# Performance work log

Measured on AMD Instinct MI355X. Metric: run time of the kernel, lower is better.

## Reference

```python
"""Hybrid autoregressive decoder trunk of DEPTH post-norm (DeepNorm) layers.
Even layers: one combined input projection whose columns are split into
  [retention q | k | v | gate | pooling input]; mixer A = chunkwise multi-scale
  retention (4 heads), mixer B = causal multi-scale pooling (4 channel groups,
  windows 2/4/8/16); outputs concatenated -> one output projection.
Odd layers: mixer C = sliding-window (128) grouped-query attention with learned
  per-head sinks and ALiBi distance penalties, computed in banded 128-blocks.
Every layer: x <- LN(alpha*x + mixer(x)); x <- LN(alpha*x + ConvGLU-FFN(x)).
Input x: (BATCH, SEQ, D_MODEL) float32. Output: (BATCH, SEQ, D_MODEL).
"""
import jax
import jax.numpy as jnp
from jax import lax

D_MODEL = 2048
BATCH = 4
SEQ = 4096
DEPTH = 4

RET_HEAD_DIM = 256
RET_HEADS = (D_MODEL // 2) // RET_HEAD_DIM
RET_WIDTH = RET_HEADS * RET_HEAD_DIM
RET_CHUNK = 128
POOL_WINDOWS = (2, 4, 8, 16)
POOL_WIDTH = D_MODEL - RET_WIDTH
POOL_GROUP = POOL_WIDTH // len(POOL_WINDOWS)
EVEN_IN = 4 * RET_WIDTH + POOL_WIDTH
ATTN_HEAD_DIM = 64
ATTN_Q_HEADS = D_MODEL // ATTN_HEAD_DIM
ATTN_KV_HEADS = ATTN_Q_HEADS // 8
ATTN_GROUP = ATTN_Q_HEADS // ATTN_KV_HEADS
ATTN_Q_WIDTH = ATTN_Q_HEADS * ATTN_HEAD_DIM
ATTN_KV_WIDTH = ATTN_KV_HEADS * ATTN_HEAD_DIM
ODD_IN = ATTN_Q_WIDTH + 2 * ATTN_KV_WIDTH
WINDOW = 128
ATTN_BLOCK = 128
D_FF = 5632
CONV_WIDTH = 3
N_EVEN = (DEPTH + 1) // 2
N_ODD = DEPTH // 2
DEEPNORM_ALPHA = (2 * DEPTH) ** 0.25
DEEPNORM_BETA = (8 * DEPTH) ** -0.25
LN_EPS = 1e-5


def layer_norm(x, g, b):
    xf = x.astype(jnp.float32)
    mu = jnp.mean(xf, axis=-1, keepdims=True)
    var = jnp.mean(jnp.square(xf - mu), axis=-1, keepdims=True)
    return ((xf - mu) * lax.rsqrt(var + LN_EPS) * g + b).astype(x.dtype)


def head_norm(y):
    mu = jnp.mean(y, axis=-1, keepdims=True)
    var = jnp.mean(jnp.square(y - mu), axis=-1, keepdims=True)
    return (y - mu) * lax.rsqrt(var + LN_EPS)


def retention_chunkwise(q, k, v):
    B, S, H, dk = q.shape
    C = RET_CHUNK
    N = S // C
    log_gamma = jnp.log1p(-(2.0 ** (-5.0 - jnp.arange(H, dtype=jnp.float32))))
    qc = q.reshape(B, N, C, H, dk)
    kc = (k * dk ** -0.5).reshape(B, N, C, H, dk)
    vc = v.reshape(B, N, C, H, v.shape[-1])
    pos = jnp.arange(C, dtype=jnp.float32)
    diff = pos[:, None] - pos[None, :]
    decay_in = jnp.where(diff[None] >= 0,
                         jnp.exp(log_gamma[:, None, None] * jnp.maximum(diff, 0.0)[None]), 0.0)
    scores = jnp.einsum('bnihd,bnjhd->bnhij', qc, kc) * decay_in
    inner = jnp.einsum('bnhij,bnjhe->bnihe', scores, vc)
    zeta = jnp.exp(log_gamma[:, None] * (C - 1.0 - pos)[None, :])
    kv = jnp.einsum('bnjhd,hj,bnjhe->bnhde', kc, zeta, vc)
    chunk_decay = jnp.exp(log_gamma * C)[:, None, None]

    def step(state, kv_n):
        return state * chunk_decay + kv_n, state

    init = jnp.zeros((B, H, dk, vc.shape[-1]), jnp.float32)
    _, prev = lax.scan(step, init, jnp.moveaxis(kv, 1, 0))
    prev = jnp.moveaxis(prev, 0, 1)
    xi = jnp.exp(log_gamma[:, None] * (pos + 1.0)[None, :])
    cross = jnp.einsum('bnihd,bnhde,hi->bnihe', qc, prev, xi)
    return (inner + cross).reshape(B, S, H, vc.shape[-1])


def multiscale_pool(u, pool_w, pool_scale):
    B, S, _ = u.shape
    uf = u.astype(jnp.float32)
    cs = jnp.cumsum(uf, axis=1)
    t = jnp.arange(S)
    outs = []
    for gi, w in enumerate(POOL_WINDOWS):
        lo, hi = gi * POOL_GROUP, (gi + 1) * POOL_GROUP
        csg = cs[..., lo:hi]
        lagged = jnp.pad(csg, ((0, 0), (w, 0), (0, 0)))[:, :S]
        count = jnp.minimum(t + 1, w).astype(jnp.float32)[None, :, None]
        pooled = (csg - lagged) / count - uf[..., lo:hi]
        outs.append(pooled @ pool_w[gi].astype(jnp.float32))
    return (jnp.concatenate(outs, axis=-1) * pool_scale.astype(jnp.float32)).astype(u.dtype)


def retention_pool_mixer(x, w_in, pool_w, pool_scale, w_out):
    B, S, _ = x.shape
    h = x @ w_in
    q, k, v, g, u = jnp.split(h, [RET_WIDTH, 2 * RET_WIDTH, 3 * RET_WIDTH, 4 * RET_WIDTH], axis=-1)
    heads = lambda a: a.astype(jnp.float32).reshape(B, S, RET_HEADS, RET_HEAD_DIM)
    y = head_norm(retention_chunkwise(heads(q), heads(k), heads(v))).reshape(B, S, RET_WIDTH)
    y_ret = (jax.nn.silu(g.astype(jnp.float32)) * y).astype(x.dtype)
    y_pool = multiscale_pool(u, pool_w, pool_scale)
    return jnp.concatenate([y_ret, y_pool], axis=-1) @ w_out


def alibi_slopes(n):
    start = 2.0 ** (-8.0 / n)
    return start ** jnp.arange(1, n + 1, dtype=jnp.float32)


def with_prev_block(a):
    pad = [(0, 0), (1, 0)] + [(0, 0)] * (a.ndim - 2)
    prev = jnp.pad(a[:, :-1], pad)
    return jnp.concatenate([prev, a], axis=2)


def swa_sink_attention(x, w_qkv, b_qkv, sinks, w_out):
    B, S, _ = x.shape
    L = ATTN_BLOCK
    NB = S // L
    h = x @ w_qkv + b_qkv
    q, k, v = jnp.split(h, [ATTN_Q_WIDTH, ATTN_Q_WIDTH + ATTN_KV_WIDTH], axis=-1)
    q = q.reshape(B, NB, L, ATTN_KV_HEADS, ATTN_GROUP, ATTN_HEAD_DIM)
    kb = with_prev_block(k.reshape(B, NB, L, ATTN_KV_HEADS, ATTN_HEAD_DIM))
    vb = with_prev_block(v.reshape(B, NB, L, ATTN_KV_HEADS, ATTN_HEAD_DIM))
    scores = jnp.einsum('bnikgd,bnjkd->bnkgij', q, kb).astype(jnp.float32) * ATTN_HEAD_DIM ** -0.5
    i = jnp.arange(L)
    j = jnp.arange(2 * L)
    delta = L + i[:, None] - j[None, :]
    s_pos = jnp.arange(NB)[:, None] * L - L + j[None, :]
    valid = (delta >= 0)[None] & (delta < WINDOW)[None] & (s_pos >= 0)[:, None, :]
    slopes = alibi_slopes(ATTN_Q_HEADS).reshape(ATTN_KV_HEADS, ATTN_GROUP)
    bias = -slopes[:, :, None, None] * delta.astype(jnp.float32)
    scores = jnp.where(valid[None, :, None, None], scores + bias[None, None], -jnp.inf)
    sink = sinks.astype(jnp.float32).reshape(ATTN_KV_HEADS, ATTN_GROUP)[None, None, :, :, None, None]
    m = jnp.maximum(jnp.max(scores, axis=-1, keepdims=True), sink)
    p = jnp.exp(scores - m)
    probs = p / (jnp.sum(p, axis=-1, keepdims=True) + jnp.exp(sink - m))
    o = jnp.einsum('bnkgij,bnjkd->bnikgd', probs.astype(vb.dtype), vb)
    return o.reshape(B, S, ATTN_Q_WIDTH) @ w_out


def conv_glu_ffn(x, w_in, conv_w, conv_b, w_out):
    S = x.shape[1]
    h = x @ w_in
    hp = jnp.pad(h, ((0, 0), (CONV_WIDTH - 1, 0), (0, 0)))
    hc = conv_b + hp[:, 0:S] * conv_w[0]
    for kk in range(1, CONV_WIDTH):
        hc = hc + hp[:, kk:kk + S] * conv_w[kk]
    gate, val = jnp.split(hc, 2, axis=-1)
    return (jax.nn.gelu(gate, approximate=False) * val) @ w_out


def setup_inputs(seed: int = 0) -> dict:
    key = jax.random.key(seed)
    ks = jax.random.split(key, 16)

    def nrm(k, shape, scale):
        return jax.random.normal(k, shape, jnp.float32) * scale

    return {
        'x': nrm(ks[0], (BATCH, SEQ, D_MODEL), 1.0),
        'ln_gain': 1.0 + nrm(ks[1], (DEPTH, 2, D_MODEL), 0.02),
        'ln_bias': nrm(ks[2], (DEPTH, 2, D_MODEL), 0.02),
        'even_w_in': nrm(ks[3], (N_EVEN, D_MODEL, EVEN_IN), D_MODEL ** -0.5),
        'pool_w': nrm(ks[4], (N_EVEN, len(POOL_WINDOWS), POOL_GROUP, POOL_GROUP), POOL_GROUP ** -0.5),
        'pool_scale': 1.0 + nrm(ks[5], (N_EVEN, POOL_WIDTH), 0.1),
        'even_w_out': nrm(ks[6], (N_EVEN, D_MODEL, D_MODEL), DEEPNORM_BETA * D_MODEL ** -0.5),
        'attn_w_qkv': nrm(ks[7], (N_ODD, D_MODEL, ODD_IN), D_MODEL ** -0.5),
        'attn_b_qkv': nrm(ks[8], (N_ODD, ODD_IN), 0.02),
        'attn_sinks': nrm(ks[9], (N_ODD, ATTN_Q_HEADS), 0.5),
        'attn_w_out': nrm(ks[10], (N_ODD, ATTN_Q_WIDTH, D_MODEL), DEEPNORM_BETA * ATTN_Q_WIDTH ** -0.5),
        'ffn_w_in': nrm(ks[11], (DEPTH, D_MODEL, 2 * D_FF), D_MODEL ** -0.5),
        'ffn_conv_w': nrm(ks[12], (DEPTH, CONV_WIDTH, 2 * D_FF), CONV_WIDTH ** -0.5),
        'ffn_conv_b': nrm(ks[13], (DEPTH, 2 * D_FF), 0.02),
        'ffn_w_out': nrm(ks[14], (DEPTH, D_FF, D_MODEL), DEEPNORM_BETA * D_FF ** -0.5),
    }


def reference(x, ln_gain, ln_bias, even_w_in, pool_w, pool_scale, even_w_out,
              attn_w_qkv, attn_b_qkv, attn_sinks, attn_w_out,
              ffn_w_in, ffn_conv_w, ffn_conv_b, ffn_w_out):
    for layer in range(DEPTH):
        li = layer // 2
        if layer % 2 == 0:
            mix = retention_pool_mixer(x, even_w_in[li], pool_w[li], pool_scale[li], even_w_out[li])
        else:
            mix = swa_sink_attention(x, attn_w_qkv[li], attn_b_qkv[li], attn_sinks[li], attn_w_out[li])
        x = layer_norm(DEEPNORM_ALPHA * x + mix, ln_gain[layer, 0], ln_bias[layer, 0])
        ffn = conv_glu_ffn(x, ffn_w_in[layer], ffn_conv_w[layer], ffn_conv_b[layer], ffn_w_out[layer])
        x = layer_norm(DEEPNORM_ALPHA * x + ffn, ln_gain[layer, 1], ln_bias[layer, 1])
    return x
```

## Files before the change

### kernel.hip

```cpp
#include <hip/hip_runtime.h>
#include <hip/hip_cooperative_groups.h>
#include <cstdio>
#include <cstdint>
namespace cg = cooperative_groups;
#ifndef EXP_REP_P0
#define EXP_REP_P0 1
#endif
#ifndef EXP_REP_RET
#define EXP_REP_RET 1
#endif
#ifndef EXP_REP_F1
#define EXP_REP_F1 1
#endif
#ifndef EXP_REP_INP
#define EXP_REP_INP 1
#endif
#ifndef EXP_REP_ATT
#define EXP_REP_ATT 1
#endif

#define LAS __attribute__((address_space(3)))
typedef unsigned short bf16_t;
typedef short bf16x8 __attribute__((ext_vector_type(8)));
typedef short s16x4 __attribute__((ext_vector_type(4)));
// ... 87 lines not shown
        f32x4 bv[2][2], sv[2][2];
#pragma unroll
        for (int bj = 0; bj < 2; ++bj)
#pragma unroll
            for (int n = 0; n < 2; ++n) { bv[bj][n] = bias ? *(const f32x4*)(bias + bcol0 + bj * HALF + 4 * n) : (f32x4){0.f, 0.f, 0.f, 0.f};
                                          sv[bj][n] = scale ? *(const f32x4*)(scale + bcol0 + bj * HALF + 4 * n) : (f32x4){1.f, 1.f, 1.f, 1.f}; }
#pragma unroll
        for (int ai = 0; ai < 2; ++ai)
#pragma unroll
            for (int m = 0; m < 4; ++m) { bf16_t* rowp = O + (size_t)(row0 + ai * HALF + m * 16) * ldc + col0;
#pragma unroll
                for (int bj = 0; bj < 2; ++bj) { f32x4 v0 = (acc[ai][bj][m][0] + bv[bj][0]) * sv[bj][0], v1 = (acc[ai][bj][m][1] + bv[bj][1]) * sv[bj][1];
                    u32x4 w; w.x = pk2(v0[0], v0[1]); w.y = pk2(v0[2], v0[3]); w.z = pk2(v1[0], v1[1]); w.w = pk2(v1[2], v1[3]);
                    *(u32x4*)(rowp + bj * HALF) = w; } }
    }
};
struct EpiRes {
    static constexpr bool PERM = false;
    const float* X; float* Y;
    __device__ __forceinline__ void operator()(f32x4 (&acc)[2][2][4][2], const Unit& u, int wr, int wc, int fr, int fq, int wid, int lane) const {
        const int row0 = u.pm * BM + wr * 64 + fr, col0 = u.pn * BM + wc * 32 + 4 * fq;
#pragma unroll
        for (int ai = 0; ai < 2; ++ai)
#pragma unroll
            for (int m = 0; m < 4; ++m) { const size_t off = (size_t)(row0 + ai * HALF + m * 16) * D + col0;
#pragma unroll
                for (int bj = 0; bj < 2; ++bj)
#pragma unroll
                    for (int n = 0; n < 2; ++n) { const f32x4 xv = *(const f32x4*)(X + off + bj * HALF + n * 16); *(f32x4*)(Y + off + bj * HALF + n * 16) = xv * ALPHA + acc[ai][bj][m][n]; }
                asm volatile("" ::: "memory"); }
    }
};

__device__ __forceinline__ float dpp_ror1(float v) { return __int_as_float(__builtin_amdgcn_update_dpp(0, __float_as_int(v), 0x121, 0xf, 0xf, false)); }
__device__ __forceinline__ float dpp_ror2(float v) { return __int_as_float(__builtin_amdgcn_update_dpp(0, __float_as_int(v), 0x122, 0xf, 0xf, false)); }
struct EpiConvGlu {
    static constexpr bool PERM = true;
    bf16_t* ACT; float* HALO; const float* cw; const float* cb; LAS float* xbuf;
    __device__ __forceinline__ void operator()(f32x4 (&acc)[2][2][4][2], const Unit& u, int wr, int wc, int fr, int fq, int wid, int lane) const {
        const int cl = 32 * wc + 8 * fq;
        if (fr >= 14) {
#pragma unroll
            for (int ai = 0; ai < 2; ++ai)
#pragma unroll
                for (int bj = 0; bj < 2; ++bj)
#pragma unroll
                    for (int n = 0; n < 2; ++n) *(LAS f32x4*)(xbuf + ((((ai * 2 + wr) * 2 + bj) * 2 + (fr - 14)) * 128 + cl + 4 * n)) = acc[ai][bj][3][n];
        }
        if (wr == 0 && fr < 2) {
#pragma unroll
            for (int bj = 0; bj < 2; ++bj)
#pragma unroll
                for (int n = 0; n < 2; ++n) *(f32x4*)(HALO + (size_t)(u.pm * 4 + fr) * FF2 + u.pn * 256 + bj * 128 + cl + 4 * n) = acc[0][bj][0][n];
        }
        if (wr == 1 && fr >= 14) {
#pragma unroll
            for (int bj = 0; bj < 2; ++bj)
#pragma unroll
                for (int n = 0; n < 2; ++n) *(f32x4*)(HALO + (size_t)(u.pm * 4 + fr - 12) * FF2 + u.pn * 256 + bj * 128 + cl + 4 * n) = acc[1][bj][3][n];
        }
        asm volatile("s_waitcnt lgkmcnt(0)" ::: "memory"); __builtin_amdgcn_s_barrier(); asm volatile("" ::: "memory");
        const int row0 = u.pm * BM + wr * 64 + fr;
#pragma unroll
        for (int n = 0; n < 2; ++n) {
            const int ch = u.pn * 128 + cl + 4 * n;
            f32x4 w[2][3], bb[2];
#pragma unroll
            for (int bj = 0; bj < 2; ++bj) { bb[bj] = *(const f32x4*)(cb + bj * FF + ch);
#pragma unroll
                for (int k = 0; k < 3; ++k) w[bj][k] = *(const f32x4*)(cw + (size_t)k * FF2 + bj * FF + ch); }
#pragma unroll
            for (int ai = 0; ai < 2; ++ai)
#pragma unroll
                for (int m = 0; m < 4; ++m) {
                    f32x4 cv[2];
#pragma unroll
                    for (int bj = 0; bj < 2; ++bj) {
                        const f32x4 cur = acc[ai][bj][m][n]; f32x4 p1, p2;
                        if (m > 0) { const f32x4 pb = acc[ai][bj][m > 0 ? m - 1 : 0][n];
#pragma unroll
                            for (int j = 0; j < 4; ++j) { const float a1 = dpp_ror1(cur[j]), a2 = dpp_ror2(cur[j]), b1 = dpp_ror1(pb[j]), b2 = dpp_ror2(pb[j]); p1[j] = fr >= 1 ? a1 : b1; p2[j] = fr >= 2 ? a2 : b2; }
                        } else {
                            f32x4 x1 = (f32x4){0.f, 0.f, 0.f, 0.f}, x2 = x1;
                            if (wr == 1 || ai == 1) { const int sai = (wr == 1) ? ai : 0, swr = (wr == 1) ? 0 : 1; const LAS float* xp = xbuf + (((sai * 2 + swr) * 2 + bj) * 2) * 128 + cl + 4 * n;
                                x1 = *(const LAS f32x4*)(xp + 128); x2 = *(const LAS f32x4*)(xp + (fr & 1) * 128); }
#pragma unroll
                            for (int j = 0; j < 4; ++j) { const float a1 = dpp_ror1(cur[j]), a2 = dpp_ror2(cur[j]); p1[j] = fr >= 1 ? a1 : x1[j]; p2[j] = fr >= 2 ? a2 : x2[j]; }
                        }
                        cv[bj] = bb[bj] + w[bj][0] * p2 + w[bj][1] * p1 + w[bj][2] * cur;
                    }
                    const f32x2 g0 = gelu_pk((f32x2){cv[0][0], cv[0][1]}), g1 = gelu_pk((f32x2){cv[0][2], cv[0][3]});
                    u32x2 o; o.x = pk2(g0.x * cv[1][0], g0.y * cv[1][1]); o.y = pk2(g1.x * cv[1][2], g1.y * cv[1][3]);
                    *(u32x2*)(ACT + (size_t)(row0 + ai * HALF + m * 16) * FF + ch) = o;
                }
        }
    }
};

struct PanelOrder {
    int c;
    __device__ bool next(int i, Unit& u) const { if (i >= 2) return false; const int x = c & 7, j = c >> 3; u.pm = 32 * i + 4 * x + (j & 3); u.pn = j >> 2; return true; }
};
struct EpiResLn {
    static constexpr bool PERM = false;
    const float* X; float* XF; bf16_t* XB; const float* g; const float* b; unsigned long long* slots; unsigned* cnt; LAS unsigned char* tl;
    __device__ __forceinline__ void operator()(f32x4 (&acc)[2][2][4][2], const Unit& u, int wr, int wc, int fr, int fq, int wid, int lane) const {
        LAS f32x2* P = (LAS f32x2*)tl; LAS f32x2* S = (LAS f32x2*)(tl + 8192);
        const int row0 = u.pm * BM + wr * 64 + fr, col0 = u.pn * BM + wc * 32 + 4 * fq;
#pragma unroll
        for (int ai = 0; ai < 2; ++ai)
#pragma unroll
            for (int m = 0; m < 4; ++m) { const size_t off = (size_t)(row0 + ai * HALF + m * 16) * D + col0;
#pragma unroll
                for (int bj = 0; bj < 2; ++bj)
#pragma unroll
                    for (int n = 0; n < 2; ++n) { f32x4 xv;
                        if (X) xv = *(const f32x4*)(X + off + bj * HALF + n * 16);
                        else { const u32x2 xw = *(const u32x2*)(XB + off + bj * HALF + n * 16); xv = (f32x4){bflo(xw.x), bfhi(xw.x), bflo(xw.y), bfhi(xw.y)}; }
                        acc[ai][bj][m][n] = xv * ALPHA + acc[ai][bj][m][n]; }
                asm volatile("" : "+v"(acc[ai][0][m][0]), "+v"(acc[ai][0][m][1]), "+v"(acc[ai][1][m][0]), "+v"(acc[ai][1][m][1]));
                float s = 0.f;
#pragma unroll
                for (int bj = 0; bj < 2; ++bj)
#pragma unroll
                    for (int n = 0; n < 2; ++n) { const f32x4 x = acc[ai][bj][m][n]; s += (x[0] + x[1]) + (x[2] + x[3]); }
                s += __shfl_xor(s, 16); s += __shfl_xor(s, 32);
                const float mw = s * (1.0f / 64.0f); float q = 0.f;
#pragma unroll
// ... 222 lines not shown
    constexpr int T0 = 2 * I_EIN, T1 = T0 + 2 * I_SQ, T2 = T1 + 8 * I_PW, T3 = T2 + 2 * I_QKV, T4 = T3 + 2 * I_SQ, T5 = T4 + 4 * I_F1, T6 = T5 + 4 * I_F2;
    for (int it = gw; it < T6; it += NGW) {
        if (it < T0) { const int li = it / I_EIN, r = it - li * I_EIN; p0_item(a.in[3] + (size_t)li * D * EIN, D, EIN, (bf16_t*)(ws + WS_EIN) + (size_t)li * EIN * D, 0, false, scr, r, F.lane); }
        else if (it < T1) { const int x = it - T0, li = x / I_SQ, r = x - li * I_SQ; p0_item(a.in[6] + (size_t)li * D * D, D, D, (bf16_t*)(ws + WS_EOUT) + (size_t)li * D * D, 0, false, scr, r, F.lane); }
        else if (it < T2) { const int x = it - T1, lg = x / I_PW, r = x - lg * I_PW, li = lg >> 2, g = lg & 3; p0_item(a.in[4] + (size_t)lg * 65536, 256, 256, (bf16_t*)(ws + WS_POOLW) + (size_t)li * 1024 * 256, g * 256, false, scr, r, F.lane); }
        else if (it < T3) { const int x = it - T2, li = x / I_QKV, r = x - li * I_QKV; p0_item(a.in[7] + (size_t)li * D * OIN, D, OIN, (bf16_t*)(ws + WS_QKVW) + (size_t)li * OIN * D, 0, false, scr, r, F.lane); }
        else if (it < T4) { const int x = it - T3, li = x / I_SQ, r = x - li * I_SQ; p0_item(a.in[10] + (size_t)li * D * D, D, D, (bf16_t*)(ws + WS_AOUT) + (size_t)li * D * D, 0, false, scr, r, F.lane); }
        else if (it < T5) { const int x = it - T4, l = x / I_F1, r = x - l * I_F1; p0_item(a.in[11] + (size_t)l * D * FF2, D, FF2, (bf16_t*)(ws + WS_F1) + (size_t)l * FF2 * D, 0, true, scr, r, F.lane); }
        else { const int x = it - T5, l = x / I_F2, r = x - l * I_F2; p0_item(a.in[14] + (size_t)l * FF * D, FF, D, (bf16_t*)(ws + WS_F2) + (size_t)l * D * FF, 0, false, scr, r, F.lane); }
    }
    const f32x4* x4 = (const f32x4*)a.in[0]; u32x2* xb = (u32x2*)(ws + WS_XB);
    for (size_t i = (size_t)F.bid * 512 + F.tid; i < (size_t)M * D / 4; i += (size_t)F.G * 512) { const f32x4 v = x4[i]; u32x2 o; o.x = pk2(v[0], v[1]); o.y = pk2(v[2], v[3]); xb[i] = o; }
}

__device__ __forceinline__ void ln_phase(const Frame& F0, const float* Y, const float* g, const float* b, float* XF, bf16_t* XB) {
    const Frame F = relaunder(F0);
    const int gw = F.bid * 8 + F.wave, NGW = F.G * 8;
    for (int row = gw; row < M; row += NGW) {
        const f32x4* yr = (const f32x4*)(Y + (size_t)row * D) + F.lane;
        f32x4 v[8]; float s = 0.f;
#pragma unroll
        for (int j = 0; j < 8; ++j) { v[j] = yr[64 * j]; s += (v[j][0] + v[j][1]) + (v[j][2] + v[j][3]); }
        const float mean = wave_sum(s) * (1.f / D); float s2 = 0.f;
#pragma unroll
        for (int j = 0; j < 8; ++j) { v[j] = v[j] - mean; s2 += (v[j][0] * v[j][0] + v[j][1] * v[j][1]) + (v[j][2] * v[j][2] + v[j][3] * v[j][3]); }
        const float rstd = 1.0f / sqrtf(wave_sum(s2) * (1.f / D) + LN_EPS);
        f32x4* xo = (f32x4*)(XF + (size_t)row * D) + F.lane; u32x2* bo = (u32x2*)(XB + (size_t)row * D) + F.lane;
#pragma unroll
        for (int j = 0; j < 8; ++j) { const f32x4 gg = ((const f32x4*)g)[F.lane + 64 * j], bb = ((const f32x4*)b)[F.lane + 64 * j];
            const f32x4 o = v[j] * rstd * gg + bb; xo[64 * j] = o; u32x2 w; w.x = pk2(o[0], o[1]); w.y = pk2(o[2], o[3]); bo[64 * j] = w; }
    }
}

__device__ __forceinline__ void conv_fixup_phase(const Frame& F0, const float* HALO, const float* cw, const float* cb, bf16_t* ACT) {
    const Frame F = relaunder(F0);
    constexpr int NCQ = FF / 4;
    for (int it = F.bid * 512 + F.tid; it < 64 * NCQ; it += F.G * 512) {
        const int pm = it / NCQ, cq = it - pm * NCQ; if ((pm & 15) == 0) continue;
        const int c = cq * 4, col = (c >> 7) * 256 + (c & 127);
        f32x4 cv[2][2];
#pragma unroll
        for (int bj = 0; bj < 2; ++bj) {
            const float* hp = HALO + (size_t)(pm * 4) * FF2 + col + bj * 128;
            const f32x4 hm2 = *(const f32x4*)(hp - 2 * FF2), hm1 = *(const f32x4*)(hp - FF2), h0 = *(const f32x4*)hp, h1 = *(const f32x4*)(hp + FF2);
            const f32x4 w0 = *(const f32x4*)(cw + bj * FF + c), w1 = *(const f32x4*)(cw + (size_t)FF2 + bj * FF + c), w2 = *(const f32x4*)(cw + (size_t)2 * FF2 + bj * FF + c), b = *(const f32x4*)(cb + bj * FF + c);
            cv[bj][0] = b + w0 * hm2 + w1 * hm1 + w2 * h0; cv[bj][1] = b + w0 * hm1 + w1 * h0 + w2 * h1;
        }
#pragma unroll
        for (int rr = 0; rr < 2; ++rr) { const f32x2 g0 = gelu_pk((f32x2){cv[0][rr][0], cv[0][rr][1]}), g1 = gelu_pk((f32x2){cv[0][rr][2], cv[0][rr][3]});
            u32x2 o; o.x = pk2(g0.x * cv[1][rr][0], g0.y * cv[1][rr][1]); o.y = pk2(g1.x * cv[1][rr][2], g1.y * cv[1][rr][3]);
            *(u32x2*)(ACT + (size_t)(pm * 256 + rr) * FF + c) = o; }
    }
}

__device__ __forceinline__ void attn_phase(const Frame& F0, const bf16_t* QKV, const float* sinks, bf16_t* MIX) {
    const Frame F = relaunder(F0);
    constexpr int RS = 144;
    LAS unsigned char* Kt = F.lds; LAS unsigned char* Vt = F.lds + 256 * RS;
    const int lane = F.lane, r = lane & 15, g4 = lane >> 4, qq = r >> 2, pp = r & 3;
    for (int u = F.bid; u < 512; u += F.G) {
        const int kvh = u & 3, n = (u >> 2) & 31, b = u >> 7, tok0 = b * SEQ + n * 128;
        for (int c = F.tid; c < 256 * 8; c += 512) { const int row = c >> 3, ch = c & 7; const bool valid = (n > 0) || (row >= 128);
            u32x4 kv = (u32x4){0u, 0u, 0u, 0u}, vv = kv;
            if (valid) { const bf16_t* src = QKV + (size_t)(tok0 - 128 + row) * OIN + 2048 + kvh * 64 + ch * 8; kv = *(const u32x4*)src; vv = *(const u32x4*)(src + 256); }
            *(LAS u32x4*)(Kt + row * RS + ch * 16) = kv; *(LAS u32x4*)(Vt + row * RS + ch * 16) = vv; }
        __syncthreads();
        const int head = kvh * 8 + F.wave;
        const float slope2 = __builtin_amdgcn_exp2f(-0.25f * (float)(head + 1)) * LOG2E, sink2 = sinks[head] * LOG2E;
        for (int rb = 0; rb < 8; ++rb) {
            const bf16_t* qp = QKV + (size_t)(tok0 + 16 * rb + r) * OIN + head * 64 + 8 * g4;
            const bf16x8 q0 = *(const bf16x8*)qp, q1 = *(const bf16x8*)(qp + 32);
            f32x4 s[9];
#pragma unroll
            for (int tt = 0; tt < 9; ++tt) { const LAS unsigned char* kp = Kt + (16 * (rb + tt) + r) * RS + 16 * g4;
                f32x4 acc = (f32x4){0.f, 0.f, 0.f, 0.f};
                acc = mfma16(*(const LAS bf16x8*)kp, q0, acc); acc = mfma16(*(const LAS bf16x8*)(kp + 64), q1, acc); s[tt] = acc; }
            const int i = 16 * rb + r; float mx = -INFINITY;
#pragma unroll
            for (int tt = 0; tt < 9; ++tt)
#pragma unroll
                for (int jj = 0; jj < 4; ++jj) { const int j = 16 * (rb + tt) + 4 * g4 + jj, delta = 128 + i - j; const bool valid = (delta >= 0) && (delta < 128) && ((n > 0) || (j >= 128));
                    const float v = s[tt][jj] * (0.125f * LOG2E) - slope2 * (float)delta; s[tt][jj] = valid ? v : -INFINITY; mx = fmaxf(mx, s[tt][jj]); }
            mx = fmaxf(mx, __shfl_xor(mx, 16)); mx = fmaxf(mx, __shfl_xor(mx, 32)); mx = fmaxf(mx, sink2);
            float sum = 0.f;
#pragma unroll
            for (int tt = 0; tt < 9; ++tt)
#pragma unroll
                for (int jj = 0; jj < 4; ++jj) { const float p = __builtin_amdgcn_exp2f(s[tt][jj] - mx); s[tt][jj] = p; sum += p; }
            sum += __shfl_xor(sum, 16); sum += __shfl_xor(sum, 32);
            const float inv = 1.0f / (sum + __builtin_amdgcn_exp2f(sink2 - mx));
            u32x2 P[10];
#pragma unroll
            for (int tt = 0; tt < 9; ++tt) { P[tt].x = pk2(s[tt][0] * inv, s[tt][1] * inv); P[tt].y = pk2(s[tt][2] * inv, s[tt][3] * inv); }
            P[9] = (u32x2){0u, 0u};
            f32x4 o[4];
#pragma unroll
            for (int te = 0; te < 4; ++te) o[te] = (f32x4){0.f, 0.f, 0.f, 0.f};
#pragma unroll
            for (int pr = 0; pr < 5; ++pr) { const int t0 = 2 * pr, t1 = (pr < 4) ? 2 * pr + 1 : 2 * pr;
                const u32x4 bw = (u32x4){P[t0].x, P[t0].y, P[2 * pr + 1].x, P[2 * pr + 1].y}; const bf16x8 bfrag = __builtin_bit_cast(bf16x8, bw);
                const LAS unsigned char* v0 = Vt + (16 * (rb + t0) + 4 * g4 + qq) * RS + 8 * pp; const LAS unsigned char* v1 = Vt + (16 * (rb + t1) + 4 * g4 + qq) * RS + 8 * pp;
#pragma unroll
                for (int te = 0; te < 4; ++te) o[te] = mfma16(cat8(vtr(v0 + 32 * te), vtr(v1 + 32 * te)), bfrag, o[te]); }
            bf16_t* op = MIX + (size_t)(tok0 + i) * D + head * 64 + 4 * g4;
#pragma unroll
            for (int te = 0; te < 4; ++te) { u32x2 w; w.x = pk2(o[te][0], o[te][1]); w.y = pk2(o[te][2], o[te][3]); *(u32x2*)(op + 16 * te) = w; }
        }
        __syncthreads();
    }
}

__device__ __forceinline__ float ret_lg2(int h) { return __builtin_amdgcn_logf(1.0f - __builtin_amdgcn_exp2f(-5.0f - (float)h)); }
constexpr int RRS = 528;

__device__ __forceinline__ void ret_kv_phase(const Frame& F0, const bf16_t* H5, float* KVT) {
    const Frame F = relaunder(F0);
    LAS unsigned char* Kt = F.lds; LAS unsigned char* Vt = F.lds + 128 * RRS;
    const int lane = F.lane, r = lane & 15, g4 = lane >> 4, qq = r >> 2, pp = r & 3, w = F.wave;
    for (int u = F.bid; u < 512; u += F.G) {
        const int h = u & 3, n = (u >> 2) & 31, b = u >> 7, tok0 = b * SEQ + n * 128; const float lg2 = ret_lg2(h);
        for (int c = F.tid; c < 128 * 32; c += 512) { const int row = c >> 5, ch = c & 31; const bf16_t* src = H5 + (size_t)(tok0 + row) * EIN + 1024 + h * 256 + ch * 8;
            const u32x4 kv = *(const u32x4*)src, vv = *(const u32x4*)(src + 1024); const float z = __builtin_amdgcn_exp2f(lg2 * (float)(127 - row)) * 0.0625f;
            u32x4 ks;
#pragma unroll
            for (int e = 0; e < 4; ++e) ks[e] = pk2(bflo(kv[e]) * z, bfhi(kv[e]) * z);
            *(LAS u32x4*)(Kt + row * RRS + ch * 16) = ks; *(LAS u32x4*)(Vt + row * RRS + ch * 16) = vv; }
        __syncthreads();
        for (int dh = 0; dh < 2; ++dh) {
            f32x4 acc[2][8];
#pragma unroll
            for (int a = 0; a < 2; ++a)
#pragma unroll
                for (int d = 0; d < 8; ++d) acc[a][d] = (f32x4){0.f, 0.f, 0.f, 0.f};
#pragma unroll
            for (int ks = 0; ks < 4; ++ks) { const int R0 = 32 * ks + 8 * g4 + qq;
                const LAS unsigned char* vb = Vt + R0 * RRS + 8 * pp; const LAS unsigned char* kb = Kt + R0 * RRS + 8 * pp + 256 * dh;
                const bf16x8 vf0 = cat8(vtr(vb + 64 * w), vtr(vb + 4 * RRS + 64 * w)), vf1 = cat8(vtr(vb + 64 * w + 32), vtr(vb + 4 * RRS + 64 * w + 32));
#pragma unroll
                for (int dt = 0; dt < 8; ++dt) { const bf16x8 kf = cat8(vtr(kb + 32 * dt), vtr(kb + 4 * RRS + 32 * dt)); acc[0][dt] = mfma16(kf, vf0, acc[0][dt]); acc[1][dt] = mfma16(kf, vf1, acc[1][dt]); } }
            float* op = KVT + (size_t)u * 65536 + (size_t)(32 * w + r) * 256 + 128 * dh + 4 * g4;
#pragma unroll
            for (int a = 0; a < 2; ++a)
#pragma unroll
                for (int dt = 0; dt < 8; ++dt) *(f32x4*)(op + a * 16 * 256 + 16 * dt) = acc[a][dt];
        }
        __syncthreads();
    }
}
__device__ __forceinline__ void pooled_phase(const Frame& F0, const bf16_t* H5, bf16_t* PO) {
    const Frame F = relaunder(F0);
    for (int it = F.bid * 512 + F.tid; it < 1024 * 128; it += F.G * 512) {
        const int cgp = it & 127, run = it >> 7, c = cgp * 8, w = 2 << (c >> 8), t0 = run * 16, p0 = t0 & (SEQ - 1);
        const bf16_t* U = H5 + 4096 + c;
        float S[8];
#pragma unroll
        for (int e = 0; e < 8; ++e) S[e] = 0.f;
        for (int s = 1; s < w; ++s) if (p0 - s >= 0) { const u32x4 x = *(const u32x4*)(U + (size_t)(t0 - s) * EIN);
#pragma unroll
            for (int e = 0; e < 4; ++e) { S[2 * e] += bflo(x[e]); S[2 * e + 1] += bfhi(x[e]); } }
        for (int k = 0; k < 16; ++k) { const int t = t0 + k, p = p0 + k; const u32x4 x = *(const u32x4*)(U + (size_t)t * EIN);
            const float rc = 1.0f / (float)((p + 1 < w) ? p + 1 : w); u32x4 o;
#pragma unroll
            for (int e = 0; e < 4; ++e) { const float a0 = bflo(x[e]), a1 = bfhi(x[e]); S[2 * e] += a0; S[2 * e + 1] += a1; o[e] = pk2(S[2 * e] * rc - a0, S[2 * e + 1] * rc - a1); }
            *(u32x4*)(PO + (size_t)t * 1024 + c) = o;
            if (p - (w - 1) >= 0) { const u32x4 y = *(const u32x4*)(U + (size_t)(t - (w - 1)) * EIN);
#pragma unroll
                for (int e = 0; e < 4; ++e) { S[2 * e] -= bflo(y[e]); S[2 * e + 1] -= bfhi(y[e]); } }
        }
    }
}
__device__ __forceinline__ void ret_scan_phase(const Frame& F0, const float* KVT, bf16_t* PREVT) {
    const Frame F = relaunder(F0);
    for (int it = F.bid * 512 + F.tid; it < 16 * 16384; it += F.G * 512) {
        const int bh = it >> 14, e4 = it & 16383, b = bh >> 2, h = bh & 3; const float cd = __builtin_amdgcn_exp2f(ret_lg2(h) * 128.0f);
        f32x4 st = (f32x4){0.f, 0.f, 0.f, 0.f};
#pragma unroll 4
        for (int n = 0; n < 31; ++n) { const size_t u = (size_t)((b * 32 + n) * 4 + h);
            st = st * cd + *(const f32x4*)(KVT + u * 65536 + (size_t)e4 * 4);
            u32x2 o; o.x = pk2(st[0], st[1]); o.y = pk2(st[2], st[3]); *(u32x2*)(PREVT + (u + 4) * 65536 + (size_t)e4 * 4) = o; }
    }
}
__device__ __forceinline__ void ret_out_phase(const Frame& F0, const bf16_t* H5, const bf16_t* PREVT, bf16_t* MIX) {
    const Frame F = relaunder(F0);
    LAS unsigned char* Kt = F.lds; LAS unsigned char* Vt = F.lds + 128 * RRS;
    const int lane = F.lane, r = lane & 15, g4 = lane >> 4, qq = r >> 2, pp = r & 3, w = F.wave;
    for (int u = F.bid; u < 512; u += F.G) {
        const int h = u & 3, n = (u >> 2) & 31, b = u >> 7, tok0 = b * SEQ + n * 128; const float lg2 = ret_lg2(h);
        for (int c = F.tid; c < 128 * 32; c += 512) { const int row = c >> 5, ch = c & 31; const bf16_t* src = H5 + (size_t)(tok0 + row) * EIN + 1024 + h * 256 + ch * 8;
            *(LAS u32x4*)(Kt + row * RRS + ch * 16) = *(const u32x4*)src; *(LAS u32x4*)(Vt + row * RRS + ch * 16) = *(const u32x4*)(src + 1024); }
        const int i = 16 * w + r;
        bf16x8 Qf[8];
        { const bf16_t* qp = H5 + (size_t)(tok0 + i) * EIN + h * 256 + 8 * g4;
#pragma unroll
          for (int kk = 0; kk < 8; ++kk) Qf[kk] = *(const bf16x8*)(qp + 32 * kk); }
        __syncthreads();
        u32x2 P[8];
#pragma unroll
        for (int tj = 0; tj < 8; ++tj) {
            P[tj] = (u32x2){0u, 0u};
            if (tj <= w) { f32x4 acc = (f32x4){0.f, 0.f, 0.f, 0.f}; const LAS unsigned char* kp = Kt + (16 * tj + r) * RRS + 16 * g4;
#pragma unroll
                for (int kk = 0; kk < 8; ++kk) acc = mfma16(*(const LAS bf16x8*)(kp + 64 * kk), Qf[kk], acc);
                float pv[4];
#pragma unroll
                for (int jj = 0; jj < 4; ++jj) { const int j = 16 * tj + 4 * g4 + jj; pv[jj] = (i >= j) ? acc[jj] * 0.0625f * __builtin_amdgcn_exp2f(lg2 * (float)(i - j)) : 0.f; }
                P[tj].x = pk2(pv[0], pv[1]); P[tj].y = pk2(pv[2], pv[3]); }
        }
        __syncthreads();
        f32x4 acc[16];
#pragma unroll
        for (int te = 0; te < 16; ++te) acc[te] = (f32x4){0.f, 0.f, 0.f, 0.f};
// ... 35 lines not shown
        for (int te = 0; te < 16; ++te) { const u32x2 gw = *(const u32x2*)(gp + 16 * te); float gv[4] = {bflo(gw.x), bfhi(gw.x), bflo(gw.y), bfhi(gw.y)}; float ov[4];
#pragma unroll
            for (int jj = 0; jj < 4; ++jj) { const float sg = gv[jj] / (1.0f + __builtin_amdgcn_exp2f(-gv[jj] * LOG2E)); ov[jj] = sg * acc[te][jj] * rstd; }
            u32x2 o; o.x = pk2(ov[0], ov[1]); o.y = pk2(ov[2], ov[3]); *(u32x2*)(op + 16 * te) = o; }
        __syncthreads();
    }
}

__device__ __forceinline__ void gemm_res_ln(const Frame& F, const XcdBarrier& bar, const bf16_t* A, const bf16_t* Bt, int K, const float* xres, float* Y, float* XF, bf16_t* XB,
                                            const float* g, const float* b, unsigned char* ws, int inst, bool last) {
    pg8::Gemm gm{A, Bt, K, K, K, 0};
    if (F.G == 256) {
        pg8::PanelOrder S{F.bid};
        pg8::EpiResLn E{xres, last ? XF : nullptr, XB, g, b, (unsigned long long*)(ws + WS_XCH) + (size_t)inst * 131072, (unsigned*)(ws + WS_CTL) + CW_LN + inst * 4096, F.lds + 131072};
        pg8::gemm_phase<pg8::EpiResLn, pg8::PanelOrder, true>(F.lds, gm, S, E);
        xcd_barrier(bar);
    } else {
        pg8::StaticOrder S; S.init(M, D, F.G, F.bid);
        pg8::EpiRes E{xres ? xres : XF, Y};
        pg8::gemm_phase<pg8::EpiRes, pg8::StaticOrder, true>(F.lds, gm, S, E);
        xcd_barrier(bar);
        ln_phase(F, Y, g, b, XF, XB);
        xcd_barrier(bar);
    }
}

__global__ void __launch_bounds__(512, 2) fwd_megakernel(Args args) {
    extern __shared__ __attribute__((aligned(16))) unsigned char lds_raw[];
    cg::grid_group grid = cg::this_grid();
    Frame F; F.lds = (LAS unsigned char*)lds_raw; F.tid = threadIdx.x; F.lane = F.tid & 63; F.wave = __builtin_amdgcn_readfirstlane(F.tid >> 6); F.G = gridDim.x; F.bid = blockIdx.x;
    unsigned char* ws = args.ws;
    bf16_t* XB = (bf16_t*)(ws + WS_XB); float* Y = (float*)(ws + WS_Y); bf16_t* MIX = (bf16_t*)(ws + WS_MIX);
    float* HALO = (float*)(ws + WS_HF); bf16_t* ACT = (bf16_t*)(ws + WS_ACT); bf16_t* H5 = (bf16_t*)(ws + WS_H5); bf16_t* QKV = (bf16_t*)(ws + WS_QKV);
    float* KVT = (float*)(ws + WS_KVT); bf16_t* PREVT = (bf16_t*)(ws + WS_PREVT); bf16_t* POOLED = (bf16_t*)(ws + WS_POOLED);
    float* XF = args.out;

    for (int u = F.tid; u < (LDS_BYTES - MISC_OFF) / 4; u += 512) ((LAS unsigned*)(F.lds + MISC_OFF))[u] = 0u;
    __syncthreads();
    const XcdBarrier bar = xcd_barrier_post((unsigned*)(ws + WS_CTL), (volatile LAS unsigned*)(F.lds + MISC_OFF));
#define GRID_BAR() xcd_barrier(bar)

    for (int rep = 0; rep < EXP_REP_P0; ++rep) p0_prologue(F, args);
    grid.sync();

    for (int layer = 0; layer < 4; ++layer) {
        const int li = layer >> 1;
        const float* xres = (layer == 0) ? args.in[0] : nullptr;
        if ((layer & 1) == 0) {
            for (int rep = 0; rep < EXP_REP_INP; ++rep)
            {
                pg8::Gemm g{XB, (const bf16_t*)(ws + WS_EIN) + (size_t)li * EIN * D, D, D, D, 0}; pg8::StaticOrder S; S.init(M, EIN, F.G, F.bid);
                pg8::EpiBf16 E{H5, EIN, nullptr, nullptr, 0};
                pg8::gemm_phase<pg8::EpiBf16, pg8::StaticOrder, true>(F.lds, g, S, E);
            }
            GRID_BAR();
            for (int rep = 0; rep < EXP_REP_RET; ++rep) {
            ret_kv_phase(F, H5, KVT);
            pooled_phase(F, H5, POOLED);
            GRID_BAR();
            ret_scan_phase(F, KVT, PREVT);
            {
                pg8::Gemm g{POOLED, (const bf16_t*)(ws + WS_POOLW) + (size_t)li * 1024 * 256, 1024, 256, 256, 256}; pg8::StaticOrder S; S.init(M, 1024, F.G, F.bid);
                pg8::EpiBf16 E{MIX, D, nullptr, args.in[5] + (size_t)li * 1024, 1024};
                pg8::gemm_phase<pg8::EpiBf16, pg8::StaticOrder, true>(F.lds, g, S, E);
            }
            GRID_BAR();
            ret_out_phase(F, H5, PREVT, MIX);
            GRID_BAR();
            }
        } else {
            {
                pg8::Gemm g{XB, (const bf16_t*)(ws + WS_QKVW) + (size_t)li * OIN * D, D, D, D, 0}; pg8::StaticOrder S; S.init(M, OIN, F.G, F.bid);
                pg8::EpiBf16 E{QKV, OIN, args.in[8] + (size_t)li * OIN, nullptr, 0};
                pg8::gemm_phase<pg8::EpiBf16, pg8::StaticOrder, true>(F.lds, g, S, E);
            }
            GRID_BAR();
            for (int rep = 0; rep < EXP_REP_ATT; ++rep) {
            attn_phase(F, QKV, args.in[9] + li * 32, MIX);
            GRID_BAR();
            }
        }
        gemm_res_ln(F, bar, MIX, ((layer & 1) == 0) ? (const bf16_t*)(ws + WS_EOUT) + (size_t)li * D * D : (const bf16_t*)(ws + WS_AOUT) + (size_t)li * D * D, D, xres, Y, XF, XB,
                    args.in[1] + (size_t)(layer * 2 + 0) * D, args.in[2] + (size_t)(layer * 2 + 0) * D, ws, layer * 2 + 0, false);
        for (int rep = 0; rep < EXP_REP_F1; ++rep)
        {
            pg8::Gemm g{XB, (const bf16_t*)(ws + WS_F1) + (size_t)layer * FF2 * D, D, D, D, 0}; pg8::StaticOrder S; S.init(M, FF2, F.G, F.bid);
            pg8::EpiConvGlu E{ACT, HALO, args.in[12] + (size_t)layer * 3 * FF2, args.in[13] + (size_t)layer * FF2, (LAS float*)(F.lds + 131072)};
            pg8::gemm_phase<pg8::EpiConvGlu, pg8::StaticOrder, true>(F.lds, g, S, E);
        }
        GRID_BAR();
        conv_fixup_phase(F, HALO, args.in[12] + (size_t)layer * 3 * FF2, args.in[13] + (size_t)layer * FF2, ACT);
        GRID_BAR();
        gemm_res_ln(F, bar, ACT, (const bf16_t*)(ws + WS_F2) + (size_t)layer * D * FF, FF, nullptr, Y, XF, XB,
                    args.in[1] + (size_t)(layer * 2 + 1) * D, args.in[2] + (size_t)(layer * 2 + 1) * D, ws, layer * 2 + 1, layer == 3);
    }
}

extern "C" void kernel_launch(void* const* d_in, const int* in_sizes, int n_in, void* d_out, int out_size, void* d_ws, size_t ws_size, hipStream_t stream) {
    static int grid = 0;
    if (grid == 0) {
        if (n_in != 15 || out_size != M * D || ws_size < WS_END) { fprintf(stderr, "kernel_launch: unexpected problem: n_in %d out %d ws %zu (need %zu)\n", n_in, out_size, ws_size, (size_t)WS_END); grid = -1; return; }
        int dev = 0, cus = 0, per_cu = 0;
        hipGetDevice(&dev); hipDeviceGetAttribute(&cus, hipDeviceAttributeMultiprocessorCount, dev);
        if (hipFuncSetAttribute((const void*)fwd_megakernel, hipFuncAttributeMaxDynamicSharedMemorySize, LDS_BYTES) != hipSuccess) { fprintf(stderr, "kernel_launch: hipFuncSetAttribute failed\n"); grid = -1; return; }
        if (hipOccupancyMaxActiveBlocksPerMultiprocessor(&per_cu, (const void*)fwd_megakernel, 512, LDS_BYTES) != hipSuccess || per_cu < 1) { fprintf(stderr, "kernel_launch: occupancy query says %d\n", per_cu); per_cu = 1; }
        (void)hipGetLastError();
        grid = cus;
    }
    if (grid < 0) return;
    Args a{};
    for (int i = 0; i < 15; ++i) a.in[i] = (const float*)d_in[i];
    a.out = (float*)d_out; a.ws = (unsigned char*)d_ws;
    if (hipMemsetAsync((char*)d_ws + WS_CTL, 0, CTL_BYTES, stream) != hipSuccess) { fprintf(stderr, "kernel_launch: memset failed\n"); return; }
    void* kargs[] = {&a};
    hipError_t e = hipLaunchCooperativeKernel((const void*)fwd_megakernel, dim3(grid), dim3(512), kargs, LDS_BYTES, stream);
    if (e != hipSuccess) fprintf(stderr, "kernel_launch: cooperative launch failed: %s (grid %d)\n", hipGetErrorString(e), grid);
}
```

Before: 6.436 ms.

## Restructure ConvGLU epilogue, store retention KV in bf16, localize conv fixup

Result: no change. 6.346 ms (median of 2 runs) (-1.4%).

```diff
diff --git a/kernel.hip b/kernel.hip
--- a/kernel.hip
+++ b/kernel.hip
@@ -143,68 +143,82 @@
     }
 };
 
-__device__ __forceinline__ float dpp_ror1(float v) { return __int_as_float(__builtin_amdgcn_update_dpp(0, __float_as_int(v), 0x121, 0xf, 0xf, false)); }
-__device__ __forceinline__ float dpp_ror2(float v) { return __int_as_float(__builtin_amdgcn_update_dpp(0, __float_as_int(v), 0x122, 0xf, 0xf, false)); }
+__device__ __forceinline__ float dpp_ror1(float v) { return __int_as_float(__builtin_amdgcn_update_dpp(0, __float_as_int(v), 0x121, 0xf, 0xf, true)); }
+__device__ __forceinline__ float dpp_ror2(float v) { return __int_as_float(__builtin_amdgcn_update_dpp(0, __float_as_int(v), 0x122, 0xf, 0xf, true)); }
 struct EpiConvGlu {
     static constexpr bool PERM = true;
     bf16_t* ACT; float* HALO; const float* cw; const float* cb; LAS float* xbuf;
-    __device__ __forceinline__ void operator()(f32x4 (&acc)[2][2][4][2], const Unit& u, int wr, int wc, int fr, int fq, int wid, int lane) const {
+    __device__ __forceinline__ void operator()(f32x4 (&acc)[2][2][4][2], const Unit& u, int wr, int wc, int fr_, int fq_, int wid, int lane_) const {
+        int lane = lane_; asm volatile("" : "+v"(lane));
+        const int fr = lane & 15, fq = lane >> 4;
         const int cl = 32 * wc + 8 * fq;
-        if (fr >= 14) {
-#pragma unroll
-            for (int ai = 0; ai < 2; ++ai)
-#pragma unroll
-                for (int bj = 0; bj < 2; ++bj)
-#pragma unroll
-                    for (int n = 0; n < 2; ++n) *(LAS f32x4*)(xbuf + ((((ai * 2 + wr) * 2 + bj) * 2 + (fr - 14)) * 128 + cl + 4 * n)) = acc[ai][bj][3][n];
-        }
-        if (wr == 0 && fr < 2) {
-#pragma unroll
-            for (int bj = 0; bj < 2; ++bj)
-#pragma unroll
-                for (int n = 0; n < 2; ++n) *(f32x4*)(HALO + (size_t)(u.pm * 4 + fr) * FF2 + u.pn * 256 + bj * 128 + cl + 4 * n) = acc[0][bj][0][n];
-        }
-        if (wr == 1 && fr >= 14) {
-#pragma unroll
-            for (int bj = 0; bj < 2; ++bj)
-#pragma unroll
-                for (int n = 0; n < 2; ++n) *(f32x4*)(HALO + (size_t)(u.pm * 4 + fr - 12) * FF2 + u.pn * 256 + bj * 128 + cl + 4 * n) = acc[1][bj][3][n];
+        LAS float* wl = xbuf + 2048;
+        {
+            const int t = wid * 64 + lane, kind = t >> 6, pr = t & 63, bj = kind >> 2, tap = kind & 3;
+            const float* src = (tap < 3) ? (cw + (size_t)tap * FF2 + bj * FF + u.pn * 128 + 2 * pr) : (cb + bj * FF + u.pn * 128 + 2 * pr);
+            const f32x2 wv = *(const f32x2*)src;
+            if (fr >= 14) {
+                unsigned xo = (unsigned)(wr * 512 + (fr - 14) * 128 + cl) * 4u; asm volatile("" : "+v"(xo));
+                LAS unsigned char* xb = (LAS unsigned char*)xbuf + xo;
+#pragma unroll
+                for (int ai = 0; ai < 2; ++ai)
+#pragma unroll
+                    for (int bj2 = 0; bj2 < 2; ++bj2)
+#pragma unroll
+                        for (int n = 0; n < 2; ++n) *(LAS f32x4*)(xb + (ai * 1024 + bj2 * 256 + 4 * n) * 4) = acc[ai][bj2][3][n];
+            }
+            if (wr == 0 && fr < 2) {
+#pragma unroll
+                for (int bj2 = 0; bj2 < 2; ++bj2)
+#pragma unroll
+                    for (int n = 0; n < 2; ++n) *(f32x4*)(HALO + (size_t)(u.pm * 4 + fr) * FF2 + u.pn * 256 + bj2 * 128 + cl + 4 * n) = acc[0][bj2][0][n];
+            }
+            if (wr == 1 && fr >= 14) {
+#pragma unroll
+                for (int bj2 = 0; bj2 < 2; ++bj2)
+#pragma unroll
+                    for (int n = 0; n < 2; ++n) *(f32x4*)(HALO + (size_t)(u.pm * 4 + fr - 12) * FF2 + u.pn * 256 + bj2 * 128 + cl + 4 * n) = acc[1][bj2][3][n];
+            }
+            *(LAS f32x2*)(wl + kind * 128 + 2 * pr) = wv;
         }
         asm volatile("s_waitcnt lgkmcnt(0)" ::: "memory"); __builtin_amdgcn_s_barrier(); asm volatile("" ::: "memory");
         const int row0 = u.pm * BM + wr * 64 + fr;
-#pragma unroll
-        for (int n = 0; n < 2; ++n) {
-            const int ch = u.pn * 128 + cl + 4 * n;
-            f32x4 w[2][3], bb[2];
-#pragma unroll
-            for (int bj = 0; bj < 2; ++bj) { bb[bj] = *(const f32x4*)(cb + bj * FF + ch);
-#pragma unroll
-                for (int k = 0; k < 3; ++k) w[bj][k] = *(const f32x4*)(cw + (size_t)k * FF2 + bj * FF + ch); }
-#pragma unroll
-            for (int ai = 0; ai < 2; ++ai)
-#pragma unroll
-                for (int m = 0; m < 4; ++m) {
-                    f32x4 cv[2];
-#pragma unroll
-                    for (int bj = 0; bj < 2; ++bj) {
-                        const f32x4 cur = acc[ai][bj][m][n]; f32x4 p1, p2;
-                        if (m > 0) { const f32x4 pb = acc[ai][bj][m > 0 ? m - 1 : 0][n];
-#pragma unroll
-                            for (int j = 0; j < 4; ++j) { const float a1 = dpp_ror1(cur[j]), a2 = dpp_ror2(cur[j]), b1 = dpp_ror1(pb[j]), b2 = dpp_ror2(pb[j]); p1[j] = fr >= 1 ? a1 : b1; p2[j] = fr >= 2 ? a2 : b2; }
-                        } else {
-                            f32x4 x1 = (f32x4){0.f, 0.f, 0.f, 0.f}, x2 = x1;
-                            if (wr == 1 || ai == 1) { const int sai = (wr == 1) ? ai : 0, swr = (wr == 1) ? 0 : 1; const LAS float* xp = xbuf + (((sai * 2 + swr) * 2 + bj) * 2) * 128 + cl + 4 * n;
-                                x1 = *(const LAS f32x4*)(xp + 128); x2 = *(const LAS f32x4*)(xp + (fr & 1) * 128); }
-#pragma unroll
-                            for (int j = 0; j < 4; ++j) { const float a1 = dpp_ror1(cur[j]), a2 = dpp_ror2(cur[j]); p1[j] = fr >= 1 ? a1 : x1[j]; p2[j] = fr >= 2 ? a2 : x2[j]; }
-                        }
-                        cv[bj] = bb[bj] + w[bj][0] * p2 + w[bj][1] * p1 + w[bj][2] * cur;
+        const float k1a = fr >= 1 ? 1.f : 0.f, k1b = 1.f - k1a, k0a = fr >= 2 ? 1.f : 0.f, k0b = 1.f - k0a;
+#pragma unroll
+        for (int n = 0; n < 2; ++n)
+#pragma unroll
+            for (int bj = 0; bj < 2; ++bj) {
+                const LAS float* wp = wl + bj * 512 + cl + 4 * n;
+                const f32x4 t0 = *(const LAS f32x4*)wp, t1 = *(const LAS f32x4*)(wp + 128), w2 = *(const LAS f32x4*)(wp + 256), bb = *(const LAS f32x4*)(wp + 384);
+                const f32x4 w1a = t1 * k1a, w1b = t1 * k1b, w0a = t0 * k0a, w0b = t0 * k0b;
+#pragma unroll
+                for (int ai = 0; ai < 2; ++ai) {
+                    f32x4 r1p = (f32x4){0.f, 0.f, 0.f, 0.f}, r2p = r1p;
+                    if (wr == 1 || ai == 1) { const int sai = (wr == 1) ? ai : 0, swr = (wr == 1) ? 0 : 1; const LAS float* xp = xbuf + (((sai * 2 + swr) * 2 + bj) * 2) * 128 + cl + 4 * n;
+                        r1p = *(const LAS f32x4*)(xp + 128); r2p = *(const LAS f32x4*)(xp + (fr & 1) * 128); }
+#pragma unroll
+                    for (int m = 0; m < 4; ++m) {
+                        const f32x4 cur = acc[ai][bj][m][n]; f32x4 r1, r2;
+#pragma unroll
+                        for (int j = 0; j < 4; ++j) { r1[j] = dpp_ror1(cur[j]); r2[j] = dpp_ror2(cur[j]); }
+                        acc[ai][bj][m][n] = bb + w2 * cur + w1a * r1 + w0a * r2 + w1b * r1p + w0b * r2p;
+                        r1p = r1; r2p = r2;
+                        asm volatile("" : "+v"(acc[ai][bj][m][n]));
                     }
-                    const f32x2 g0 = gelu_pk((f32x2){cv[0][0], cv[0][1]}), g1 = gelu_pk((f32x2){cv[0][2], cv[0][3]});
-                    u32x2 o; o.x = pk2(g0.x * cv[1][0], g0.y * cv[1][1]); o.y = pk2(g1.x * cv[1][2], g1.y * cv[1][3]);
-                    *(u32x2*)(ACT + (size_t)(row0 + ai * HALF + m * 16) * FF + ch) = o;
                 }
-        }
+            }
+        const int ch = u.pn * 128 + cl;
+#pragma unroll
+        for (int ai = 0; ai < 2; ++ai)
+#pragma unroll
+            for (int m = 0; m < 4; ++m) {
+                u32x4 o;
+#pragma unroll
+                for (int n = 0; n < 2; ++n) { const f32x4 gv = acc[ai][0][m][n], vv = acc[ai][1][m][n];
+                    const f32x2 g0 = gelu_pk((f32x2){gv[0], gv[1]}), g1 = gelu_pk((f32x2){gv[2], gv[3]});
+                    o[2 * n] = pk2(g0.x * vv[0], g0.y * vv[1]); o[2 * n + 1] = pk2(g1.x * vv[2], g1.y * vv[3]); }
+                *(u32x4*)(ACT + (size_t)(row0 + ai * HALF + m * 16) * FF + ch) = o;
+            }
     }
 };
 
@@ -493,25 +507,34 @@
     }
 }
 
+__device__ __forceinline__ void conv_fixup_item(int pm, int cq, const float* HALO, const float* cw, const float* cb, bf16_t* ACT) {
+    const int c = cq * 4, col = (c >> 7) * 256 + (c & 127);
+    f32x4 cv[2][2];
+#pragma unroll
+    for (int bj = 0; bj < 2; ++bj) {
+        const float* hp = HALO + (size_t)(pm * 4) * FF2 + col + bj * 128;
+        const f32x4 hm2 = *(const f32x4*)(hp - 2 * FF2), hm1 = *(const f32x4*)(hp - FF2), h0 = *(const f32x4*)hp, h1 = *(const f32x4*)(hp + FF2);
+        const f32x4 w0 = *(const f32x4*)(cw + bj * FF + c), w1 = *(const f32x4*)(cw + (size_t)FF2 + bj * FF + c), w2 = *(const f32x4*)(cw + (size_t)2 * FF2 + bj * FF + c), b = *(const f32x4*)(cb + bj * FF + c);
+        cv[bj][0] = b + w0 * hm2 + w1 * hm1 + w2 * h0; cv[bj][1] = b + w0 * hm1 + w1 * h0 + w2 * h1;
+    }
+#pragma unroll
+    for (int rr = 0; rr < 2; ++rr) { const f32x2 g0 = gelu_pk((f32x2){cv[0][rr][0], cv[0][rr][1]}), g1 = gelu_pk((f32x2){cv[0][rr][2], cv[0][rr][3]});
+        u32x2 o; o.x = pk2(g0.x * cv[1][rr][0], g0.y * cv[1][rr][1]); o.y = pk2(g1.x * cv[1][rr][2], g1.y * cv[1][rr][3]);
+        *(u32x2*)(ACT + (size_t)(pm * 256 + rr) * FF + c) = o; }
+}
 __device__ __forceinline__ void conv_fixup_phase(const Frame& F0, const float* HALO, const float* cw, const float* cb, bf16_t* ACT) {
     const Frame F = relaunder(F0);
     constexpr int NCQ = FF / 4;
-    for (int it = F.bid * 512 + F.tid; it < 64 * NCQ; it += F.G * 512) {
-        const int pm = it / NCQ, cq = it - pm * NCQ; if ((pm & 15) == 0) continue;
-        const int c = cq * 4, col = (c >> 7) * 256 + (c & 127);
-        f32x4 cv[2][2];
-#pragma unroll
-        for (int bj = 0; bj < 2; ++bj) {
-            const float* hp = HALO + (size_t)(pm * 4) * FF2 + col + bj * 128;
-            const f32x4 hm2 = *(const f32x4*)(hp - 2 * FF2), hm1 = *(const f32x4*)(hp - FF2), h0 = *(const f32x4*)hp, h1 = *(const f32x4*)(hp + FF2);
-            const f32x4 w0 = *(const f32x4*)(cw + bj * FF + c), w1 = *(const f32x4*)(cw + (size_t)FF2 + bj * FF + c), w2 = *(const f32x4*)(cw + (size_t)2 * FF2 + bj * FF + c), b = *(const f32x4*)(cb + bj * FF + c);
-            cv[bj][0] = b + w0 * hm2 + w1 * hm1 + w2 * h0; cv[bj][1] = b + w0 * hm1 + w1 * h0 + w2 * h1;
-        }
-#pragma unroll
-        for (int rr = 0; rr < 2; ++rr) { const f32x2 g0 = gelu_pk((f32x2){cv[0][rr][0], cv[0][rr][1]}), g1 = gelu_pk((f32x2){cv[0][rr][2], cv[0][rr][3]});
-            u32x2 o; o.x = pk2(g0.x * cv[1][rr][0], g0.y * cv[1][rr][1]); o.y = pk2(g1.x * cv[1][rr][2], g1.y * cv[1][rr][3]);
-            *(u32x2*)(ACT + (size_t)(pm * 256 + rr) * FF + c) = o; }
-    }
+    for (int it = F.bid * 512 + F.tid; it < 64 * NCQ; it += F.G * 512) { const int pm = it / NCQ, cq = it - pm * NCQ; if ((pm & 15) == 0) continue; conv_fixup_item(pm, cq, HALO, cw, cb, ACT); }
+}
+__device__ __forceinline__ void conv_fixup_own(const Frame& F0, const float* HALO, const float* cw, const float* cb, bf16_t* ACT) {
+    const Frame F = relaunder(F0);
+    constexpr int NCQ = FF / 4;
+    const int x = F.bid & 7, j = F.bid >> 3;
+#pragma unroll 1
+    for (int i = 0; i < 2; ++i) { const int pm = 32 * i + 4 * x + (j & 3); if ((pm & 15) == 0) continue;
+        for (int cq = F.tid; cq < NCQ; cq += 512) conv_fixup_item(pm, cq, HALO, cw, cb, ACT); }
+    asm volatile("s_waitcnt vmcnt(0)" ::: "memory"); __syncthreads();
 }
 
 __device__ __forceinline__ void attn_phase(const Frame& F0, const bf16_t* QKV, const float* sinks, bf16_t* MIX) {
@@ -574,7 +597,7 @@
 __device__ __forceinline__ float ret_lg2(int h) { return __builtin_amdgcn_logf(1.0f - __builtin_amdgcn_exp2f(-5.0f - (float)h)); }
 constexpr int RRS = 528;
 
-__device__ __forceinline__ void ret_kv_phase(const Frame& F0, const bf16_t* H5, float* KVT) {
+__device__ __forceinline__ void ret_kv_phase(const Frame& F0, const bf16_t* H5, bf16_t* KVT) {
     const Frame F = relaunder(F0);
     LAS unsigned char* Kt = F.lds; LAS unsigned char* Vt = F.lds + 128 * RRS;
     const int lane = F.lane, r = lane & 15, g4 = lane >> 4, qq = r >> 2, pp = r & 3, w = F.wave;
@@ -599,11 +622,11 @@
                 const bf16x8 vf0 = cat8(vtr(vb + 64 * w), vtr(vb + 4 * RRS + 64 * w)), vf1 = cat8(vtr(vb + 64 * w + 32), vtr(vb + 4 * RRS + 64 * w + 32));
 #pragma unroll
                 for (int dt = 0; dt < 8; ++dt) { const bf16x8 kf = cat8(vtr(kb + 32 * dt), vtr(kb + 4 * RRS + 32 * dt)); acc[0][dt] = mfma16(kf, vf0, acc[0][dt]); acc[1][dt] = mfma16(kf, vf1, acc[1][dt]); } }
-            float* op = KVT + (size_t)u * 65536 + (size_t)(32 * w + r) * 256 + 128 * dh + 4 * g4;
+            bf16_t* op = KVT + (size_t)u * 65536 + (size_t)(32 * w + r) * 256 + 128 * dh + 4 * g4;
 #pragma unroll
             for (int a = 0; a < 2; ++a)
 #pragma unroll
-                for (int dt = 0; dt < 8; ++dt) *(f32x4*)(op + a * 16 * 256 + 16 * dt) = acc[a][dt];
+                for (int dt = 0; dt < 8; ++dt) { u32x2 o; o.x = pk2(acc[a][dt][0], acc[a][dt][1]); o.y = pk2(acc[a][dt][2], acc[a][dt][3]); *(u32x2*)(op + a * 16 * 256 + 16 * dt) = o; }
         }
         __syncthreads();
     }
@@ -630,14 +653,14 @@
         }
     }
 }
-__device__ __forceinline__ void ret_scan_phase(const Frame& F0, const float* KVT, bf16_t* PREVT) {
+__device__ __forceinline__ void ret_scan_phase(const Frame& F0, const bf16_t* KVT, bf16_t* PREVT) {
     const Frame F = relaunder(F0);
     for (int it = F.bid * 512 + F.tid; it < 16 * 16384; it += F.G * 512) {
         const int bh = it >> 14, e4 = it & 16383, b = bh >> 2, h = bh & 3; const float cd = __builtin_amdgcn_exp2f(ret_lg2(h) * 128.0f);
         f32x4 st = (f32x4){0.f, 0.f, 0.f, 0.f};
-#pragma unroll 4
+#pragma unroll 8
         for (int n = 0; n < 31; ++n) { const size_t u = (size_t)((b * 32 + n) * 4 + h);
-            st = st * cd + *(const f32x4*)(KVT + u * 65536 + (size_t)e4 * 4);
+            { const u32x2 kw = *(const u32x2*)(KVT + u * 65536 + (size_t)e4 * 4); st = st * cd + (f32x4){bflo(kw.x), bfhi(kw.x), bflo(kw.y), bfhi(kw.y)}; }
             u32x2 o; o.x = pk2(st[0], st[1]); o.y = pk2(st[2], st[3]); *(u32x2*)(PREVT + (u + 4) * 65536 + (size_t)e4 * 4) = o; }
     }
 }
@@ -739,7 +762,7 @@
     unsigned char* ws = args.ws;
     bf16_t* XB = (bf16_t*)(ws + WS_XB); float* Y = (float*)(ws + WS_Y); bf16_t* MIX = (bf16_t*)(ws + WS_MIX);
     float* HALO = (float*)(ws + WS_HF); bf16_t* ACT = (bf16_t*)(ws + WS_ACT); bf16_t* H5 = (bf16_t*)(ws + WS_H5); bf16_t* QKV = (bf16_t*)(ws + WS_QKV);
-    float* KVT = (float*)(ws + WS_KVT); bf16_t* PREVT = (bf16_t*)(ws + WS_PREVT); bf16_t* POOLED = (bf16_t*)(ws + WS_POOLED);
+    bf16_t* KVT = (bf16_t*)(ws + WS_KVT); bf16_t* PREVT = (bf16_t*)(ws + WS_PREVT); bf16_t* POOLED = (bf16_t*)(ws + WS_POOLED);
     float* XF = args.out;
 
     for (int u = F.tid; u < (LDS_BYTES - MISC_OFF) / 4; u += 512) ((LAS unsigned*)(F.lds + MISC_OFF))[u] = 0u;
@@ -796,8 +819,8 @@
             pg8::gemm_phase<pg8::EpiConvGlu, pg8::StaticOrder, true>(F.lds, g, S, E);
         }
         GRID_BAR();
-        conv_fixup_phase(F, HALO, args.in[12] + (size_t)layer * 3 * FF2, args.in[13] + (size_t)layer * FF2, ACT);
-        GRID_BAR();
+        if (F.G == 256) conv_fixup_own(F, HALO, args.in[12] + (size_t)layer * 3 * FF2, args.in[13] + (size_t)layer * FF2, ACT);
+        else { conv_fixup_phase(F, HALO, args.in[12] + (size_t)layer * 3 * FF2, args.in[13] + (size_t)layer * FF2, ACT); GRID_BAR(); }
         gemm_res_ln(F, bar, ACT, (const bf16_t*)(ws + WS_F2) + (size_t)layer * D * FF, FF, nullptr, Y, XF, XB,
                     args.in[1] + (size_t)(layer * 2 + 1) * D, args.in[2] + (size_t)(layer * 2 + 1) * D, ws, layer * 2 + 1, layer == 3);
     }
```
